# Kernel tuning notes

Measured on AMD Instinct MI355X. Metric: run time of the kernel, lower is better.

The kernel has to match this reference:

```python
"""Hybrid chunk-causal streaming-encoder trunk (interleaved token mixers).

Layer i uses token mixer (i mod 3): 0 = differential attention (NoPE, block-causal
chunk mask), 1 = S5 grouped complex-diagonal state space (ZOH, associative scan, GLU),
2 = multi-scale retention (chunkwise recurrent, rotary, per-head decay).
Every layer: x += mixer(rmsnorm(x)); x += sqrelu_mlp(rmsnorm(x)). Final rmsnorm.

Input  x: (BATCH, SEQ, D_MODEL) float32
Output  : (BATCH, SEQ, D_MODEL)
"""
import math
import jax, jax.numpy as jnp
from jax import lax

D_MODEL = 2048
BATCH = 4
SEQ = 4096
DEPTH = 4

CHUNK = 64
N_MIXERS = 3
EPS = 1e-6
DA_HEAD_DIM = 128
DA_HEADS = D_MODEL // (2 * DA_HEAD_DIM)
DA_VALUE_DIM = 2 * DA_HEAD_DIM
Q_BLOCK = 128
S5_GROUP = 16
S5_GROUPS = D_MODEL // S5_GROUP
S5_STATE = 64
S5_DT_MIN = 0.001
S5_DT_MAX = 0.1
RET_QK_DIM = 256
RET_HEADS = D_MODEL // RET_QK_DIM
RET_V_DIM = 2 * RET_QK_DIM
ROPE_BASE = 10000.0
D_FF = 4 * D_MODEL
N_A = (DEPTH + N_MIXERS - 1) // N_MIXERS
N_B = (DEPTH + N_MIXERS - 2) // N_MIXERS
N_C = DEPTH // N_MIXERS


F32 = jnp.float32


def rmsnorm(x, g):
    xf = x.astype(F32)
    y = xf * lax.rsqrt(jnp.mean(xf * xf, axis=-1, keepdims=True) + EPS)
    return (y * g.astype(F32)).astype(x.dtype)


def rotary(t, pos):
    half = t.shape[-1] // 2
    inv = 1.0 / (ROPE_BASE ** jnp.linspace(0.0, 1.0, half, dtype=F32))
    ang = pos[:, None] * inv[None, :]
    cos = jnp.cos(ang)[None, :, None, :]
    sin = jnp.sin(ang)[None, :, None, :]
    t1, t2 = t[..., :half], t[..., half:]
    return jnp.concatenate([t1 * cos - t2 * sin, t1 * sin + t2 * cos], axis=-1)


def diff_attention(h, w_in, lam_p, subln_g, w_out, lambda_init):
    B, S, D = h.shape
    q, k, v = jnp.split(h @ w_in, 3, axis=-1)
    q = q.reshape(B, S, DA_HEADS, 2, DA_HEAD_DIM).astype(F32) * DA_HEAD_DIM ** -0.5
    k = k.reshape(B, S, DA_HEADS, 2, DA_HEAD_DIM).astype(F32)
    v = v.reshape(B, S, DA_HEADS, DA_VALUE_DIM).astype(F32)
    lp = lam_p.astype(F32)
    lam = jnp.exp(jnp.sum(lp[0] * lp[1])) - jnp.exp(jnp.sum(lp[2] * lp[3])) + lambda_init
    n_blk = S // Q_BLOCK
    k_chunk = jnp.arange(S) // CHUNK
    q_blocks = q.reshape(B, n_blk, Q_BLOCK, DA_HEADS, 2, DA_HEAD_DIM).swapaxes(0, 1)

    def block(args):
        qb, bi = args
        q_chunk = (bi * Q_BLOCK + jnp.arange(Q_BLOCK)) // CHUNK
        mask = k_chunk[None, :] <= q_chunk[:, None]
        s = jnp.einsum('bqhtd,bkhtd->bhtqk', qb, k)
        p = jax.nn.softmax(jnp.where(mask, s, -jnp.inf), axis=-1)
        pd = p[:, :, 0] - lam * p[:, :, 1]
        return jnp.einsum('bhqk,bkhe->bqhe', pd, v)

    o = lax.map(block, (q_blocks, jnp.arange(n_blk)))
    o = o.swapaxes(0, 1).reshape(B, S, DA_HEADS, DA_VALUE_DIM)
    o = o * lax.rsqrt(jnp.mean(o * o, axis=-1, keepdims=True) + EPS)
    o = o * subln_g.astype(F32) * (1.0 - lambda_init)
    return o.reshape(B, S, D).astype(h.dtype) @ w_out


def _scan_combine(first, second):
    a1r, a1i, b1r, b1i = first
    a2r, a2i, b2r, b2i = second
    ar = a2r * a1r - a2i * a1i
    ai = a2r * a1i + a2i * a1r
    br = a2r * b1r - a2i * b1i + b2r
    bi = a2r * b1i + a2i * b1r + b2i
    return (ar, ai, br, bi)


def s5_mixer(h, a_re, a_im, log_dt, b_re, b_im, c_re, c_im, d_skip, w_glu):
    B, S, D = h.shape
    lam_re = a_re.astype(F32)
    lam_im = a_im.astype(F32)
    dt = jnp.exp(log_dt.astype(F32))[:, None]
    mag = jnp.exp(lam_re * dt)
    ab_re = mag * jnp.cos(lam_im * dt)
    ab_im = mag * jnp.sin(lam_im * dt)
    den = lam_re * lam_re + lam_im * lam_im
    nr, ni = ab_re - 1.0, ab_im
    coef_re = (nr * lam_re + ni * lam_im) / den
    coef_im = (ni * lam_re - nr * lam_im) / den
    br, bim = b_re.astype(F32), b_im.astype(F32)
    bb_re = coef_re[..., None] * br - coef_im[..., None] * bim
    bb_im = coef_re[..., None] * bim + coef_im[..., None] * br
    cr, ci = c_re.astype(F32), c_im.astype(F32)
    a_seq_re = jnp.broadcast_to(ab_re, (S, S5_GROUPS, S5_STATE))
    a_seq_im = jnp.broadcast_to(ab_im, (S, S5_GROUPS, S5_STATE))
    u = h.astype(F32).reshape(B, S, S5_GROUPS, S5_GROUP)

    def per_sequence(u_s):
        bu_re = jnp.einsum('sgc,gpc->sgp', u_s, bb_re)
        bu_im = jnp.einsum('sgc,gpc->sgp', u_s, bb_im)
        _, _, x_re, x_im = lax.associative_scan(
            _scan_combine, (a_seq_re, a_seq_im, bu_re, bu_im), axis=0)
        return jnp.einsum('sgp,gcp->sgc', x_re, cr) - jnp.einsum('sgp,gcp->sgc', x_im, ci)

    y = lax.map(per_sequence, u).reshape(B, S, D)
    y = y + d_skip.astype(F32) * h.astype(F32)
    g = jax.nn.gelu(y).astype(h.dtype)
    val, gate = jnp.split(g @ w_glu, 2, axis=-1)
    return val * jax.nn.sigmoid(gate)


def retention_mixer(h, w_in, w_out):
    B, S, D = h.shape
    proj = h @ w_in
    q, k, v, g = jnp.split(proj, [D, 2 * D, 4 * D], axis=-1)
    pos = jnp.arange(S, dtype=F32)
    q = rotary(q.reshape(B, S, RET_HEADS, RET_QK_DIM).astype(F32), pos)
    k = rotary(k.reshape(B, S, RET_HEADS, RET_QK_DIM).astype(F32), pos) * RET_QK_DIM ** -0.5
    v = v.reshape(B, S, RET_HEADS, RET_V_DIM).astype(F32)
    log_gamma = jnp.log(1.0 - jnp.exp2(-5.0 - jnp.arange(RET_HEADS, dtype=F32)))
    idx = jnp.arange(CHUNK, dtype=F32)
    intra_decay = jnp.exp(log_gamma[:, None, None] * jnp.abs(idx[:, None] - idx[None, :]))
    q_decay = jnp.exp(log_gamma[None, :] * (idx[:, None] + 1.0))
    k_decay = jnp.exp(log_gamma[None, :] * (CHUNK - 1.0 - idx[:, None]))
    chunk_decay = jnp.exp(log_gamma * CHUNK)
    n_ch = S // CHUNK

    def to_chunks(t):
        return t.reshape(B, n_ch, CHUNK, *t.shape[2:]).swapaxes(0, 1)

    def step(R, inp):
        qc, kc, vc = inp
        s = jnp.einsum('bnhd,bmhd->bhnm', qc, kc) * intra_decay
        o = jnp.einsum('bhnm,bmhe->bnhe', s, vc)
        o = o + jnp.einsum('bnhd,bhde->bnhe', qc * q_decay[..., None], R)
        R = R * chunk_decay[None, :, None, None] + jnp.einsum(
            'bmhd,bmhe->bhde', kc * k_decay[..., None], vc)
        return R, o

    R0 = jnp.zeros((B, RET_HEADS, RET_QK_DIM, RET_V_DIM), F32)
    _, o = lax.scan(step, R0, (to_chunks(q), to_chunks(k), to_chunks(v)))
    o = o.swapaxes(0, 1).reshape(B, S, RET_HEADS, RET_V_DIM)
    o = o * lax.rsqrt(jnp.mean(o * o, axis=-1, keepdims=True) + EPS)
    o = (jax.nn.silu(g.astype(F32)) * o.reshape(B, S, RET_HEADS * RET_V_DIM)).astype(h.dtype)
    return o @ w_out


def sqrelu_mlp(h, w1, w2):
    a = jax.nn.relu(h @ w1)
    return (a * a) @ w2


def setup_inputs(seed: int = 0) -> dict:
    key = jax.random.key(seed)
    ks = jax.random.split(key, 24)
    D = D_MODEL

    def w(k, shape, fan_in):
        return jax.random.normal(k, shape, F32) * fan_in ** -0.5

    def gain(k, shape):
        return 1.0 + 0.02 * jax.random.normal(k, shape, F32)

    G, P, C = S5_GROUPS, S5_STATE, S5_GROUP
    return {
        "x": jax.random.normal(ks[0], (BATCH, SEQ, D), F32),
        "norm_mix": gain(ks[1], (DEPTH, D)),
        "norm_mlp": gain(ks[2], (DEPTH, D)),
        "norm_final": gain(ks[3], (D,)),
        "a_w_in": w(ks[4], (N_A, D, 3 * D), D),
        "a_lambda": 0.1 * jax.random.normal(ks[5], (N_A, 4, DA_HEAD_DIM), F32),
        "a_subln": gain(ks[6], (N_A, DA_VALUE_DIM)),
        "a_w_out": w(ks[7], (N_A, D, D), D),
        "b_a_re": -0.5 + 0.01 * jax.random.normal(ks[8], (N_B, G, P), F32),
        "b_a_im": jnp.pi * jnp.arange(P, dtype=F32)[None, None, :]
                  + 0.01 * jax.random.normal(ks[9], (N_B, G, P), F32),
        "b_log_dt": jax.random.uniform(ks[10], (N_B, G), F32,
                                       math.log(S5_DT_MIN), math.log(S5_DT_MAX)),
        "b_b_re": w(ks[11], (N_B, G, P, C), 2 * C),
        "b_b_im": w(ks[12], (N_B, G, P, C), 2 * C),
        "b_c_re": w(ks[13], (N_B, G, C, P), 2 * P),
        "b_c_im": w(ks[14], (N_B, G, C, P), 2 * P),
        "b_d": jax.random.normal(ks[15], (N_B, D), F32),
        "b_w_glu": w(ks[16], (N_B, D, 2 * D), D),
        "c_w_in": w(ks[17], (N_C, D, 6 * D), D),
        "c_w_out": w(ks[18], (N_C, 2 * D, D), 2 * D),
        "mlp_w1": w(ks[19], (DEPTH, D, D_FF), D),
        "mlp_w2": w(ks[20], (DEPTH, D_FF, D), D_FF),
    }


def reference(x, norm_mix, norm_mlp, norm_final, a_w_in, a_lambda, a_subln, a_w_out,
              b_a_re, b_a_im, b_log_dt, b_b_re, b_b_im, b_c_re, b_c_im, b_d, b_w_glu,
              c_w_in, c_w_out, mlp_w1, mlp_w2):
    for i in range(DEPTH):
        kind = i % N_MIXERS
        j = i // N_MIXERS
        h = rmsnorm(x, norm_mix[i])
        if kind == 0:
            lambda_init = 0.8 - 0.6 * math.exp(-0.3 * i)
            mix = diff_attention(h, a_w_in[j], a_lambda[j], a_subln[j], a_w_out[j], lambda_init)
        elif kind == 1:
            mix = s5_mixer(h, b_a_re[j], b_a_im[j], b_log_dt[j], b_b_re[j], b_b_im[j],
                           b_c_re[j], b_c_im[j], b_d[j], b_w_glu[j])
        else:
            mix = retention_mixer(h, c_w_in[j], c_w_out[j])
        x = x + mix
        x = x + sqrelu_mlp(rmsnorm(x, norm_mlp[i]), mlp_w1[i], mlp_w2[i])
    return rmsnorm(x, norm_final)
```

## Files before the change

kernel.hip:

```cpp
#include <hip/hip_runtime.h>
#include <hip/hip_cooperative_groups.h>
#include <cstdio>
#include <cstdint>
namespace cg = cooperative_groups;

#define LAS __attribute__((address_space(3)))
typedef unsigned short bf16_t;
typedef short bf16x8 __attribute__((ext_vector_type(8)));
typedef short s16x4 __attribute__((ext_vector_type(4)));
typedef float f32x4 __attribute__((ext_vector_type(4)));
typedef float f32x2 __attribute__((ext_vector_type(2)));
typedef float f32x16 __attribute__((ext_vector_type(16)));
typedef unsigned u32x4 __attribute__((ext_vector_type(4)));
typedef unsigned u32x2 __attribute__((ext_vector_type(2)));

constexpr int T_ = 16384, D_ = 2048, S_ = 4096;
constexpr float EPS_ = 1e-6f;
constexpr int LDS_PHASE_BYTES = 156672;
constexpr int LDS_BYTES = LDS_PHASE_BYTES + 16;

constexpr size_t SZ_A_IN = 6144ull * 2048 * 2, SZ_A_OUT = 2048ull * 2048 * 2, SZ_W1 = 8192ull * 2048 * 2;
constexpr size_t OFF_WT_A_IN = 0;
constexpr size_t OFF_WT_A_OUT = OFF_WT_A_IN + 2 * SZ_A_IN;
constexpr size_t OFF_WT_GLU = OFF_WT_A_OUT + 2 * SZ_A_OUT;
// ... 509 lines not shown
        float* rssq = (float*)(ws + OFF_RSQP);
        for (int i = bid * 512 + tid; i < 64 * T_; i += G * 512) rssq[i] = 0.f;
    }
    {
        float* par = (float*)(ws + OFF_PAR);
        for (int i = bid * 512 + tid; i < PAR_N; i += G * 512) {
            float v;
            if (i < PAR_NFINAL) v = p.norm_mix[D_ + i];
            else if (i < PAR_LAM) v = p.norm_final[i - PAR_NFINAL];
            else if (i < PAR_SUBLN) v = p.a_lambda[i - PAR_LAM];
            else if (i < PAR_BD) v = p.a_subln[i - PAR_SUBLN];
            else v = p.b_d[i - PAR_BD];
            par[i] = v;
        }
    }
    {
        f32x2* rot = (f32x2*)(ws + OFF_ROT);
        for (int i = bid * 512 + tid; i < 4096 * 128; i += G * 512) {
            const int pos = i >> 7, j = i & 127;
            const double inv = exp(-9.210340371976184 * ((double)j / 127.0));
            float s, c; sincos_red((double)pos * inv, s, c);
            f32x2 v; v.x = c; v.y = s; rot[i] = v;
        }
    }
    {
        bf16_t* Bm = (bf16_t*)(ws + OFF_S5B); bf16_t* Cm = (bf16_t*)(ws + OFF_S5C); f32x2* AB = (f32x2*)(ws + OFF_S5AB);
        const float* gmix = p.norm_mix + 1 * D_;
        for (int i = bid * 512 + tid; i < 128 * 64; i += G * 512) {
            const int g = i >> 6, pp = i & 63;
            const float lre = p.b_a_re[i], lim = p.b_a_im[i];
            const float dt = __expf(p.b_log_dt[g]);
            const float mag = __expf(lre * dt);
            float sn, cs; sincos_red((double)lim * (double)dt, sn, cs);
            const float abr = mag * cs, abi = mag * sn;
            const float den = lre * lre + lim * lim;
            const float nr = abr - 1.0f, ni = abi;
            const float cr_ = (nr * lre + ni * lim) / den, ci_ = (ni * lre - nr * lim) / den;
            f32x2 ab; ab.x = abr; ab.y = abi; AB[i] = ab;
#pragma unroll
            for (int c = 0; c < 16; ++c) {
                const float br = p.b_b_re[(size_t)i * 16 + c], bi = p.b_b_im[(size_t)i * 16 + c];
                const float gm = gmix[g * 16 + c];
                Bm[((size_t)g * 128 + pp) * 16 + c] = f2bf((cr_ * br - ci_ * bi) * gm);
                Bm[((size_t)g * 128 + 64 + pp) * 16 + c] = f2bf((cr_ * bi + ci_ * br) * gm);
                Cm[((size_t)g * 16 + c) * 128 + pp] = f2bf(p.b_c_re[((size_t)g * 16 + c) * 64 + pp]);
                Cm[((size_t)g * 16 + c) * 128 + 64 + pp] = f2bf(-p.b_c_im[((size_t)g * 16 + c) * 64 + pp]);
            }
        }
    }
}

__device__ __forceinline__ void attn_phase(const Params& p, int j, float lambda_init, unsigned char* shm) {
    const int tid = otid(), wid = __builtin_amdgcn_readfirstlane(tid >> 6), lane = tid & 63, r32 = lane & 31, hi = lane >> 5;
    const bf16_t* qkv = (const bf16_t*)(p.ws + OFF_BIG);
    bf16_t* oa = (bf16_t*)(p.ws + OFF_OA);
    float* scr = (float*)(p.ws + OFF_ATT_SCR) + (size_t)obid() * 2 * 32768;
    float lam;
    { const float* lp = (const float*)(p.ws + OFF_PAR) + PAR_LAM + (size_t)j * 512;
      float a = lp[lane] * lp[128 + lane] + lp[64 + lane] * lp[192 + lane];
      float b = lp[256 + lane] * lp[384 + lane] + lp[320 + lane] * lp[448 + lane];
#pragma unroll
      for (int o = 32; o > 0; o >>= 1) { a += __shfl_xor(a, o); b += __shfl_xor(b, o); }
      lam = __expf(a) - __expf(b) + lambda_init; lam = __uint_as_float(__builtin_amdgcn_readfirstlane(__float_as_uint(lam))); }
    const float* sub = (const float*)(p.ws + OFF_PAR) + PAR_SUBLN + (size_t)j * 256;
    const int c = obid(); const int xcd = c & 7, jj = c >> 3;
    const int bh = xcd * 4 + (jj >> 3), pi = jj & 7;
    const int b = bh >> 3, h = bh & 7;
#pragma unroll 1
    for (int it = 0; it < 2; ++it) {
        const int qb = it == 0 ? (15 - pi) : pi;
        const int NT = 4 * qb + 4, ntw = 4 * qb + (wid >> 1) + 1;
        const size_t tok0 = (size_t)b * S_ + (size_t)qb * 256;
        f32x16 o[4];
#pragma unroll 1
        for (int ps = 0; ps < 4; ++ps) {
            const int e = ps >> 1, t = ps & 1;
            float* sc = scr + e * 32768;
            att::attn_body(qkv + tok0 * 6144 + h * 256 + t * 128, qkv + (size_t)b * S_ * 6144 + 2048 + h * 256 + t * 128,
                           qkv + (size_t)b * S_ * 6144 + 4096 + h * 256 + e * 128, NT, ntw, (char*)shm, o);
            if (t == 0) {
#pragma unroll
                for (int d = 0; d < 4; ++d)
#pragma unroll
                    for (int r = 0; r < 16; ++r) sc[tid * 64 + d * 16 + r] = o[d][r];
            } else {
#pragma unroll
                for (int d = 0; d < 4; ++d)
#pragma unroll
                    for (int r = 0; r < 16; ++r) { const float cv = sc[tid * 64 + d * 16 + r] - lam * o[d][r]; o[d][r] = cv; if (e == 0) sc[tid * 64 + d * 16 + r] = cv; }
            }
        }
        float ssq[16];
#pragma unroll
        for (int r = 0; r < 16; ++r) { float s = 0.f;
#pragma unroll
            for (int d = 0; d < 4; ++d) { const float c0 = scr[tid * 64 + d * 16 + r]; s += c0 * c0 + o[d][r] * o[d][r]; }
#pragma unroll
            for (int of = 16; of > 0; of >>= 1) s += __shfl_xor(s, of);
            ssq[r] = rsqrtf(s * (1.0f / 256.0f) + EPS_) * (1.0f - lambda_init); }
#pragma unroll
        for (int r = 0; r < 16; ++r) {
            const size_t row = tok0 + wid * 32 + att::crow(r, hi);
            bf16_t* op = oa + row * D_ + h * 256;
#pragma unroll
            for (int d = 0; d < 4; ++d) {
                const int col = d * 32 + r32;
                op[col] = f2bf(scr[tid * 64 + d * 16 + r] * ssq[r] * sub[col]);
                op[128 + col] = f2bf(o[d][r] * ssq[r] * sub[128 + col]);
            }
        }
    }
}

template <bool FINAL>
__device__ __forceinline__ void s5_phase(const Params& p, unsigned char* shm) {
    const int tid = otid(), wid = tid >> 6, lane = tid & 63, r32 = lane & 31, hi = lane >> 5, fr = lane & 15, fq = lane >> 4;
    const bf16_t* xb = (const bf16_t*)(p.ws + OFF_XB);
    const float* ss = (const float*)(p.ws + OFF_SSP) + (size_t)2 * 32 * T_;
    float* rsfin = (float*)(p.ws + OFF_RSFIN);
    const bf16_t* Bm = (const bf16_t*)(p.ws + OFF_S5B); const bf16_t* Cm = (const bf16_t*)(p.ws + OFF_S5C); const f32x2* AB = (const f32x2*)(p.ws + OFF_S5AB);
    f32x2* E = (f32x2*)(p.ws + OFF_BIG);
    bf16_t* gl = (bf16_t*)(p.ws + OFF_OA);
    bf16_t* Xs = (bf16_t*)shm + wid * (32 * 136);
    const float* gmix = (const float*)(p.ws + OFF_PAR) + PAR_GMIX; const float* dsk = (const float*)(p.ws + OFF_PAR) + PAR_BD;
    float* partL = (float*)(shm + 8 * 8704); float* rsL = partL + 512;
#pragma unroll 1
    for (int bc = obid(); bc < 256; bc += gridDim.x) {
      const int chunk = bc & 63, b = bc >> 6;
      const size_t t0 = (size_t)b * S_ + chunk * 64;
      __syncthreads();
      if (FINAL) { if (tid < 64) rsL[tid] = rsfin[t0 + tid]; }
      else {
          { const int row = tid & 63, part = tid >> 6; float a = 0.f;
#pragma unroll
            for (int k = 0; k < 4; ++k) a += ss[(size_t)(part * 4 + k) * T_ + t0 + row];
            partL[part * 64 + row] = a; }
          __syncthreads();
          if (tid < 64) { float tot = 0.f;
#pragma unroll
              for (int k = 0; k < 8; ++k) tot += partL[k * 64 + tid];
              const float r = rsqrtf(tot * (1.0f / D_) + EPS_); rsL[tid] = r; rsfin[t0 + tid] = r; }
      }
      __syncthreads();
#pragma unroll 1
      for (int goct = 0; goct < 16; ++goct) {
        const int g = goct * 8 + wid; const int pp = r32 + 32 * hi;
        const f32x2 ab = AB[g * 64 + pp];
        bf16x8 bfr[4];
#pragma unroll
        for (int nb = 0; nb < 4; ++nb) bfr[nb] = *(const bf16x8*)(Bm + ((size_t)g * 128 + nb * 32 + r32) * 16 + hi * 8);
        float xr = 0.f, xi = 0.f;
        bf16x8 cfr[4]; float gm4[4], ds4[4];
        if (FINAL) {
            float pr = ab.x, pi_ = ab.y;
#pragma unroll
            for (int s = 0; s < 6; ++s) { const float nr = pr * pr - pi_ * pi_, ni = 2.f * pr * pi_; pr = nr; pi_ = ni; }
            const f32x2* Ep = E + ((size_t)(b * 128 + g) * 64) * 64 + pp;
            for (int c2 = 0; c2 < chunk; c2 += 8) { f32x2 e8[8];
#pragma unroll
                for (int k = 0; k < 8; ++k) { const int ci = (c2 + k) < 63 ? (c2 + k) : 63; e8[k] = Ep[(size_t)ci * 64]; }
#pragma unroll
                for (int k = 0; k < 8; ++k) if (c2 + k < chunk) { const float nr = pr * xr - pi_ * xi + e8[k].x, ni = pr * xi + pi_ * xr + e8[k].y; xr = nr; xi = ni; } }
#pragma unroll
            for (int ks = 0; ks < 4; ++ks) cfr[ks] = *(const bf16x8*)(Cm + ((size_t)g * 16 + fr) * 128 + ks * 32 + fq * 8);
#pragma unroll
            for (int jx = 0; jx < 4; ++jx) { gm4[jx] = gmix[g * 16 + 4 * fq + jx]; ds4[jx] = dsk[g * 16 + 4 * fq + jx]; }
        }
#pragma unroll
        for (int half = 0; half < 2; ++half) {
            const size_t trow = t0 + half * 32 + r32;
            const float rs = rsL[half * 32 + r32];
            const u32x4 raw = *(const u32x4*)(xb + trow * D_ + g * 16 + hi * 8);
            u32x4 sc4;
            sc4.x = cvt_pk_bf16(bflo(raw.x) * rs, bfhi(raw.x) * rs); sc4.y = cvt_pk_bf16(bflo(raw.y) * rs, bfhi(raw.y) * rs);
            sc4.z = cvt_pk_bf16(bflo(raw.z) * rs, bfhi(raw.z) * rs); sc4.w = cvt_pk_bf16(bflo(raw.w) * rs, bfhi(raw.w) * rs);
            const bf16x8 afr = *reinterpret_cast<const bf16x8*>(&sc4);
            f32x16 c0 = __builtin_amdgcn_mfma_f32_32x32x16_bf16(afr, bfr[0], f32x16{}, 0, 0, 0);
            f32x16 c1 = __builtin_amdgcn_mfma_f32_32x32x16_bf16(afr, bfr[1], f32x16{}, 0, 0, 0);
            f32x16 c2 = __builtin_amdgcn_mfma_f32_32x32x16_bf16(afr, bfr[2], f32x16{}, 0, 0, 0);
            f32x16 c3 = __builtin_amdgcn_mfma_f32_32x32x16_bf16(afr, bfr[3], f32x16{}, 0, 0, 0);
#pragma unroll
            for (int i = 0; i < 16; ++i) {
                auto r0 = __builtin_amdgcn_permlane32_swap(__float_as_uint(c0[i]), __float_as_uint(c1[i]), false, false);
                c0[i] = __uint_as_float(r0[0]); c1[i] = __uint_as_float(r0[1]);
                auto r1 = __builtin_amdgcn_permlane32_swap(__float_as_uint(c2[i]), __float_as_uint(c3[i]), false, false);
                c2[i] = __uint_as_float(r1[0]); c3[i] = __uint_as_float(r1[1]);
            }
#pragma unroll
            for (int t = 0; t < 32; ++t) {
                const int q = t >> 3, s = t & 7, idx = 4 * q + (s & 3);
                const float bur = (s < 4) ? c0[idx] : c1[idx], bui = (s < 4) ? c2[idx] : c3[idx];
                const float nr = ab.x * xr - ab.y * xi + bur, ni = ab.x * xi + ab.y * xr + bui;
                xr = nr; xi = ni;
                if (FINAL) { Xs[t * 136 + pp] = f2bf(xr); Xs[t * 136 + 64 + pp] = f2bf(xi); }
            }
            if (FINAL) {
                asm volatile("s_waitcnt lgkmcnt(0)" ::: "memory");
#pragma unroll
                for (int m = 0; m < 2; ++m) {
                    f32x4 acc = {0.f, 0.f, 0.f, 0.f};
#pragma unroll
                    for (int ks = 0; ks < 4; ++ks) {
                        const bf16x8 xf = *(const bf16x8*)(Xs + (m * 16 + fr) * 136 + ks * 32 + fq * 8);
                        acc = __builtin_amdgcn_mfma_f32_16x16x32_bf16(cfr[ks], xf, acc, 0, 0, 0);
                    }
                    const size_t tr2 = t0 + half * 32 + m * 16 + fr;
                    const float rs2 = rsL[half * 32 + m * 16 + fr];
                    const u32x2 hx = *(const u32x2*)(xb + tr2 * D_ + g * 16 + 4 * fq);
                    const float h0 = bflo(hx.x) * rs2 * gm4[0], h1 = bfhi(hx.x) * rs2 * gm4[1], h2 = bflo(hx.y) * rs2 * gm4[2], h3 = bfhi(hx.y) * rs2 * gm4[3];
                    const float y0 = gelu_tanh(acc[0] + ds4[0] * h0), y1 = gelu_tanh(acc[1] + ds4[1] * h1), y2 = gelu_tanh(acc[2] + ds4[2] * h2), y3 = gelu_tanh(acc[3] + ds4[3] * h3);
                    u32x2 w; w.x = cvt_pk_bf16(y0, y1); w.y = cvt_pk_bf16(y2, y3);
                    *(u32x2*)(gl + tr2 * D_ + g * 16 + 4 * fq) = w;
                }
                asm volatile("s_waitcnt lgkmcnt(0)" ::: "memory");
            }
        }
        if (!FINAL) { f32x2 e; e.x = xr; e.y = xi; E[((size_t)(b * 128 + g) * 64 + chunk) * 64 + pp] = e; }
      }
    }
}

__device__ __forceinline__ void ret_phase(const Params& p, unsigned char* shm, float* rssq) {
    const int tid = otid(), wid = tid >> 6, lane = tid & 63, fr = lane & 15, fq = lane >> 4;
    const bf16_t* ret = (const bf16_t*)(p.ws + OFF_BIG);
    bf16_t* ao = (bf16_t*)(p.ws + OFF_OA);
    constexpr int QS = 264, TS = 72;
    bf16_t* Qs = (bf16_t*)shm; bf16_t* Ks = Qs + 64 * QS; bf16_t* KTs = Ks + 64 * QS; bf16_t* VTs = KTs + 256 * TS; bf16_t* Ss = VTs + 64 * TS; bf16_t* RTs = Ss + 64 * TS;
    const int c = obid(); const int xcd = c & 7, jj = c >> 3;
    const int bh = xcd * 4 + (jj >> 3), sl = jj & 7;
    const int b = bh >> 3, h = bh & 7;
    const float lg = logf(1.0f - exp2f(-5.0f - (float)h));
    const float cdec = __expf(lg * 64.0f);
    const int mi = wid >> 1, ni0 = 2 * (wid & 1);
    const float qdec = __expf(lg * (float)(16 * mi + fr + 1));
    float idec[2][4];
#pragma unroll
    for (int t = 0; t < 2; ++t)
#pragma unroll
        for (int j = 0; j < 4; ++j) { const int n = 16 * mi + fr, m = 16 * (ni0 + t) + 4 * fq + j; idec[t][j] = __expf(lg * (fabsf((float)(n - m)) - (float)(63 - m))); }
    f32x4 R[4][2];
#pragma unroll
    for (int a = 0; a < 4; ++a)
#pragma unroll
        for (int d = 0; d < 2; ++d) R[a][d] = (f32x4){0.f, 0.f, 0.f, 0.f};
    const size_t tokb = (size_t)b * S_;
    const bf16_t* qsrc = ret + (tokb + lane) * 12288 + h * 256 + wid * 32;
    const bf16_t* ksrc = qsrc + 2048;
    const bf16_t* vsrc = ret + (tokb + lane) * 12288 + 4096 + h * 512 + sl * 64 + wid * 8;
    u32x4 pq[4], pk[4], pv; u32x2 pg[2], cg2[2];
    const bf16_t* gsrc = ret + (tokb + 16 * mi + fr) * 12288 + 8192 + h * 512 + sl * 64 + 16 * ni0 + 4 * fq;
#pragma unroll
    for (int j = 0; j < 4; ++j) { pq[j] = *(const u32x4*)(qsrc + j * 8); pk[j] = *(const u32x4*)(ksrc + j * 8); }
    pv = *(const u32x4*)vsrc;
    pg[0] = *(const u32x2*)gsrc; pg[1] = *(const u32x2*)(gsrc + 16);
    for (int ch = 0; ch < 64; ++ch) {
        __syncthreads();
        cg2[0] = pg[0]; cg2[1] = pg[1];
#pragma unroll
        for (int j = 0; j < 4; ++j) {
            *(u32x4*)(Qs + lane * QS + wid * 32 + j * 8) = pq[j];
            *(u32x4*)(Ks + lane * QS + wid * 32 + j * 8) = pk[j];
            const unsigned kw[4] = {pk[j].x, pk[j].y, pk[j].z, pk[j].w};
#pragma unroll
            for (int i = 0; i < 4; ++i) {
                KTs[(wid * 32 + j * 8 + 2 * i) * TS + lane] = (bf16_t)(kw[i] & 0xffffu);
                KTs[(wid * 32 + j * 8 + 2 * i + 1) * TS + lane] = (bf16_t)(kw[i] >> 16);
            }
        }
        { const unsigned vw[4] = {pv.x, pv.y, pv.z, pv.w};
#pragma unroll
          for (int i = 0; i < 4; ++i) { VTs[(wid * 8 + 2 * i) * TS + lane] = (bf16_t)(vw[i] & 0xffffu); VTs[(wid * 8 + 2 * i + 1) * TS + lane] = (bf16_t)(vw[i] >> 16); } }
#pragma unroll
        for (int ei = 0; ei < 4; ++ei)
#pragma unroll
            for (int di = 0; di < 2; ++di) { u32x2 w; w.x = cvt_pk_bf16(R[ei][di][0], R[ei][di][1]); w.y = cvt_pk_bf16(R[ei][di][2], R[ei][di][3]);
                *(u32x2*)(RTs + (16 * ei + fr) * QS + wid * 32 + 16 * di + 4 * fq) = w; }
        if (ch + 1 < 64) {
            const size_t adv = (size_t)(ch + 1) * 64 * 12288;
#pragma unroll
            for (int j = 0; j < 4; ++j) { pq[j] = *(const u32x4*)(qsrc + adv + j * 8); pk[j] = *(const u32x4*)(ksrc + adv + j * 8); }
            pv = *(const u32x4*)(vsrc + adv);
            pg[0] = *(const u32x2*)(gsrc + adv); pg[1] = *(const u32x2*)(gsrc + adv + 16);
        }
        __syncthreads();
        bf16x8 qa[8];
        {
            f32x4 sacc[2] = {{0.f, 0.f, 0.f, 0.f}, {0.f, 0.f, 0.f, 0.f}};
#pragma unroll
            for (int ks = 0; ks < 8; ++ks) qa[ks] = *(const bf16x8*)(Qs + (16 * mi + fr) * QS + ks * 32 + fq * 8);
#pragma unroll
            for (int ks = 0; ks < 8; ++ks) {
#pragma unroll
                for (int t = 0; t < 2; ++t) { const bf16x8 bf = *(const bf16x8*)(Ks + (16 * (ni0 + t) + fr) * QS + ks * 32 + fq * 8);
                    sacc[t] = __builtin_amdgcn_mfma_f32_16x16x32_bf16(bf, qa[ks], sacc[t], 0, 0, 0); }
            }
#pragma unroll
            for (int t = 0; t < 2; ++t) { u32x2 w; w.x = cvt_pk_bf16(sacc[t][0] * idec[t][0], sacc[t][1] * idec[t][1]); w.y = cvt_pk_bf16(sacc[t][2] * idec[t][2], sacc[t][3] * idec[t][3]);
                *(u32x2*)(Ss + (16 * mi + fr) * TS + 16 * (ni0 + t) + 4 * fq) = w; }
        }
        __syncthreads();
        {
            f32x4 oi[2] = {{0.f, 0.f, 0.f, 0.f}, {0.f, 0.f, 0.f, 0.f}}, oc[2] = {{0.f, 0.f, 0.f, 0.f}, {0.f, 0.f, 0.f, 0.f}};
#pragma unroll
            for (int ks = 0; ks < 2; ++ks) {
                const bf16x8 af = *(const bf16x8*)(Ss + (16 * mi + fr) * TS + ks * 32 + fq * 8);
#pragma unroll
                for (int t = 0; t < 2; ++t) { const bf16x8 bf = *(const bf16x8*)(VTs + (16 * (ni0 + t) + fr) * TS + ks * 32 + fq * 8);
                    oi[t] = __builtin_amdgcn_mfma_f32_16x16x32_bf16(bf, af, oi[t], 0, 0, 0); }
            }
#pragma unroll
            for (int ks = 0; ks < 8; ++ks) {
#pragma unroll
                for (int t = 0; t < 2; ++t) { const bf16x8 bf = *(const bf16x8*)(RTs + (16 * (ni0 + t) + fr) * QS + ks * 32 + fq * 8);
                    oc[t] = __builtin_amdgcn_mfma_f32_16x16x32_bf16(bf, qa[ks], oc[t], 0, 0, 0); }
            }
            const size_t tok = tokb + (size_t)ch * 64 + 16 * mi + fr;
            float sq = 0.f;
#pragma unroll
            for (int t = 0; t < 2; ++t) {
                const int e = sl * 64 + 16 * (ni0 + t) + 4 * fq;
                const u32x2 gw = cg2[t];
                f32x4 ov = oi[t] + oc[t] * qdec;
                sq += ov[0] * ov[0] + ov[1] * ov[1] + ov[2] * ov[2] + ov[3] * ov[3];
                u32x2 w; w.x = cvt_pk_bf16(ov[0] * bflo(gw.x), ov[1] * bfhi(gw.x)); w.y = cvt_pk_bf16(ov[2] * bflo(gw.y), ov[3] * bfhi(gw.y));
                *(u32x2*)(ao + tok * 4096 + h * 512 + e) = w;
            }
            sq += __shfl_xor(sq, 16); sq += __shfl_xor(sq, 32);
            if (fq == 0) atomicAdd(rssq + (size_t)(sl * 4 + mi) * 0 + (size_t)sl * (T_ * 8) + tok * 8 + h, sq);
        }
#pragma unroll
        for (int ei = 0; ei < 4; ++ei)
#pragma unroll
            for (int di = 0; di < 2; ++di) R[ei][di] *= cdec;
#pragma unroll
        for (int ks = 0; ks < 2; ++ks) {
            bf16x8 bfk[2];
#pragma unroll
            for (int di = 0; di < 2; ++di) bfk[di] = *(const bf16x8*)(KTs + (wid * 32 + 16 * di + fr) * TS + ks * 32 + fq * 8);
#pragma unroll
            for (int ei = 0; ei < 4; ++ei) { const bf16x8 af = *(const bf16x8*)(VTs + (16 * ei + fr) * TS + ks * 32 + fq * 8);
#pragma unroll
                for (int di = 0; di < 2; ++di) R[ei][di] = __builtin_amdgcn_mfma_f32_16x16x32_bf16(bfk[di], af, R[ei][di], 0, 0, 0); }
        }
    }
}

__device__ __forceinline__ void ret2_phase(const Params& p) {
    bf16_t* ao = (bf16_t*)(p.ws + OFF_OA); const float* rssq = (const float*)(p.ws + OFF_RSQP);
    const size_t nvec = (size_t)T_ * 4096 / 8;
    for (size_t i = (size_t)obid() * 512 + otid(); i < nvec; i += (size_t)gridDim.x * 512) {
        const size_t t = i >> 9; const int hh = (int)((i & 511) >> 6);
        float rsum = 0.f;
#pragma unroll
        for (int sl = 0; sl < 8; ++sl) rsum += rssq[(size_t)sl * (T_ * 8) + t * 8 + hh];
        const float rs = rsqrtf(rsum * (1.0f / 512.0f) + EPS_);
        u32x4 w = *(u32x4*)(ao + i * 8);
        w.x = cvt_pk_bf16(bflo(w.x) * rs, bfhi(w.x) * rs); w.y = cvt_pk_bf16(bflo(w.y) * rs, bfhi(w.y) * rs);
        w.z = cvt_pk_bf16(bflo(w.z) * rs, bfhi(w.z) * rs); w.w = cvt_pk_bf16(bflo(w.w) * rs, bfhi(w.w) * rs);
        *(u32x4*)(ao + i * 8) = w;
    }
}

__device__ __forceinline__ void final_phase(const Params& p) {
    const float* ss = (const float*)(p.ws + OFF_SSP) + (size_t)8 * 32 * T_;
    const int tid = otid();
    const f32x4 g = *(const f32x4*)((const float*)(p.ws + OFF_PAR) + PAR_NFINAL + tid * 4);
    for (int row = obid(); row < T_; row += gridDim.x) {
        float ssum = ss[(size_t)(tid & 31) * T_ + row];
#pragma unroll
        for (int o = 16; o > 0; o >>= 1) ssum += __shfl_xor(ssum, o);
        const float rs = rsqrtf(ssum * (1.0f / D_) + EPS_);
        f32x4 v = *(f32x4*)(p.out + (size_t)row * D_ + tid * 4);
        v = v * rs * g;
        *(f32x4*)(p.out + (size_t)row * D_ + tid * 4) = v;
    }
}

enum { OP_PREP = 0, OP_A_IN, OP_ATTN, OP_A_OUT, OP_S5A, OP_S5C, OP_GLU, OP_C_IN, OP_RET, OP_RET2, OP_C_OUT, OP_W1, OP_W2, OP_FINAL };
#ifndef PHMASK
#define PHMASK 0xffff
#endif
#define PHON(b) ((PHMASK >> (b)) & 1)
constexpr int NPH = 23;
__device__ const unsigned char PROG_OP[NPH] = { OP_PREP,
    OP_A_IN, OP_ATTN, OP_A_OUT, OP_W1, OP_W2,
    OP_S5A, OP_S5C, OP_GLU, OP_W1, OP_W2,
    OP_C_IN, OP_RET, OP_RET2, OP_C_OUT, OP_W1, OP_W2,
    OP_A_IN, OP_ATTN, OP_A_OUT, OP_W1, OP_W2,
    OP_FINAL };
__device__ const unsigned char PROG_LAYER[NPH] = { 0, 0, 0, 0, 0, 0, 1, 1, 1, 1, 1, 2, 2, 2, 2, 2, 2, 3, 3, 3, 3, 3, 3 };

struct GemmDesc { unsigned long long a_off, b_off; int N, K, ss_idx, mode; };
#define GD_NONE {0, 0, 0, 0, 0, 0}
#define GD_A_IN(L)  {OFF_XB, OFF_WT_A_IN + (L / 3) * SZ_A_IN, 6144, 2048, 2 * L, 0}
#define GD_A_OUT(L) {OFF_OA, OFF_WT_A_OUT + (L / 3) * SZ_A_OUT, 2048, 2048, 2 * L + 1, 0}
#define GD_W1(L)    {OFF_XB, OFF_WT_W1 + L * SZ_W1, 8192, 2048, 2 * L + 1, 1}
#define GD_W2(L)    {OFF_BIG, OFF_WT_W2 + L * SZ_W1, 2048, 8192, 2 * L + 2, 0}
#define GD_GLU(L)   {OFF_OA, OFF_WT_GLU, 4096, 2048, 2 * L + 1, 1}
#define GD_C_IN(L)  {OFF_XB, OFF_WT_C_IN, 12288, 2048, 2 * L, 2}
#define GD_C_OUT(L) {OFF_OA, OFF_WT_C_OUT, 2048, 4096, 2 * L + 1, 0}
__device__ const GemmDesc GD[NPH] = { GD_NONE,
    GD_A_IN(0ull), GD_NONE, GD_A_OUT(0ull), GD_W1(0ull), GD_W2(0ull),
    GD_NONE, GD_NONE, GD_GLU(1ull), GD_W1(1ull), GD_W2(1ull),
    GD_C_IN(2ull), GD_NONE, GD_NONE, GD_C_OUT(2ull), GD_W1(2ull), GD_W2(2ull),
    GD_A_IN(3ull), GD_NONE, GD_A_OUT(3ull), GD_W1(3ull), GD_W2(3ull),
    GD_NONE };

#define XB_TMO      128
#define XB_XCNT(j)  (256  + 64 * (j))
#define XB_XSUB(j)  (1280 + 64 * (j))
#define XB_XGEN(j)  (2304 + 64 * (j))
#define XB_TOP      3328
#define XB_TOPGEN   3392
#define XCD_BAR_WORDS 3456
#define XB_SPIN_CAP (1u << 22)
__device__ __forceinline__ unsigned xb_ld(unsigned* p)              { return __hip_atomic_load(p, __ATOMIC_RELAXED, __HIP_MEMORY_SCOPE_AGENT); }
__device__ __forceinline__ unsigned xb_add(unsigned* p, unsigned v) { return __hip_atomic_fetch_add(p, v, __ATOMIC_RELAXED, __HIP_MEMORY_SCOPE_AGENT); }
__device__ __forceinline__ unsigned xb_xcc_id() { return (unsigned)__builtin_amdgcn_s_getreg((3 << 11) | 20) & 0xFu; }
#define XB_SPIN(cond, bar) do { unsigned _sp = 0; while (cond) { __builtin_amdgcn_s_sleep(1); \
    if ((++_sp & 255u) == 0u) { if (xb_ld(&(bar)[XB_TMO])) break; if (_sp > XB_SPIN_CAP) { atomicAdd(&(bar)[XB_TMO], 1u); break; } } } } while (0)
struct XcdBarrier { unsigned* bar; unsigned x; volatile LAS unsigned* st; };
__device__ __forceinline__ XcdBarrier xcd_barrier_post(unsigned* bar, volatile LAS unsigned* st) {
    XcdBarrier b; b.bar = bar; b.x = xb_xcc_id(); b.st = st;
    if (threadIdx.x == 0) (void)xb_add(&bar[XB_XCNT(b.x)], 1u);
    return b;
}
__device__ __forceinline__ void xcd_barrier_complete(unsigned* bar, unsigned x, unsigned& nloc, unsigned& nx) {
    const unsigned G = gridDim.x * gridDim.y * gridDim.z;
    unsigned sum, cnt, mine, sp = 0u;
    for (;;) {
        sum = 0u; cnt = 0u; mine = 0u;
#pragma unroll
        for (unsigned j = 0; j < 16; ++j) { const unsigned c = xb_ld(&bar[XB_XCNT(j)]); sum += c; cnt += (c > 0u) ? 1u : 0u; mine = (j == x) ? c : mine; }
        if (sum == G) break;
        __builtin_amdgcn_s_sleep(1);
        if ((++sp & 255u) == 0u) { if (xb_ld(&bar[XB_TMO])) break; if (sp > XB_SPIN_CAP) { atomicAdd(&bar[XB_TMO], 1u); break; } }
    }
    nloc = mine > 0u ? mine : 1u; nx = cnt > 0u ? cnt : 1u;
}
__device__ __forceinline__ void xcd_barrier(unsigned char* ws, unsigned char* shm) {
    XcdBarrier b; b.bar = (unsigned*)(ws + OFF_BAR); b.x = xb_xcc_id(); b.st = (volatile LAS unsigned*)((LAS unsigned char*)shm + LDS_PHASE_BYTES);
    asm volatile("s_waitcnt vmcnt(0) lgkmcnt(0)" ::: "memory");
    __syncthreads();
    if (threadIdx.x == 0) {
        unsigned* bar = b.bar;
        __builtin_amdgcn_s_waitcnt(0);
        unsigned nloc = b.st[0], nx = b.st[1];
        if (nloc == 0u) { xcd_barrier_complete(bar, b.x, nloc, nx); b.st[0] = nloc; b.st[1] = nx; }
        const unsigned old = xb_add(&bar[XB_XSUB(b.x)], 1u);
        const unsigned gen = old / nloc;
        if (old + 1u == (gen + 1u) * nloc) {
            __builtin_amdgcn_fence(__ATOMIC_RELEASE, "agent");
            asm volatile("s_waitcnt vmcnt(0)" ::: "memory");
            const unsigned og = xb_add(&bar[XB_TOP], 1u);
            const unsigned tg = og / nx;
            if (og + 1u == (tg + 1u) * nx) xb_add(&bar[XB_TOPGEN], 1u);
            else XB_SPIN(xb_ld(&bar[XB_TOPGEN]) == tg, bar);
            __builtin_amdgcn_fence(__ATOMIC_ACQUIRE, "agent");
            xb_add(&bar[XB_XGEN(b.x)], 1u);
            asm volatile("s_waitcnt vmcnt(0)" ::: "memory");
        } else {
            XB_SPIN(xb_ld(&bar[XB_XGEN(b.x)]) == gen, bar);
            __builtin_amdgcn_fence(__ATOMIC_ACQUIRE, "agent");
            asm volatile("s_waitcnt vmcnt(0)" ::: "memory");
        }
    }
    __syncthreads();
}
__device__ __forceinline__ void gsync_cg(cg::grid_group& grid) {
    asm volatile("s_waitcnt vmcnt(0) lgkmcnt(0)" ::: "memory");
    grid.sync();
    __builtin_amdgcn_fence(__ATOMIC_ACQUIRE, "agent");
    asm volatile("s_waitcnt vmcnt(0) lgkmcnt(0)" ::: "memory");
}

__global__ void __launch_bounds__(512, 2) fwd_megakernel(Params p, int ph_lo, int ph_hi) {
    extern __shared__ __attribute__((aligned(16))) unsigned char shm[];
    cg::grid_group grid = cg::this_grid();
    volatile LAS unsigned* xst = (volatile LAS unsigned*)((LAS unsigned char*)shm + LDS_PHASE_BYTES);
    if (threadIdx.x == 0) { xst[0] = 0u; xst[1] = 0u; }
    __syncthreads();
    (void)xcd_barrier_post((unsigned*)(p.ws + OFF_BAR), xst);
#ifndef DUPMASK
#define DUPMASK 0
#endif
    if (PHON(0) && ph_lo == 0) {
#pragma unroll 1
        for (int rp_ = 0; rp_ < ((DUPMASK & 1) ? 2 : 1); ++rp_) { prep_phase(p, shm); if (ph_hi > 1) gsync_cg(grid); } }
    for (int ph = (ph_lo < 1 ? 1 : ph_lo); ph < ph_hi; ++ph) {
        const int op = PROG_OP[ph], L = PROG_LAYER[ph];
        const int nrep_ = ((DUPMASK >> op) & 1) ? 2 : 1;
#pragma unroll 1
        for (int rp_ = 0; rp_ < nrep_; ++rp_) {
        unsigned char* ws = p.ws; asm volatile("" : "+s"(ws));
        float* ssb = (float*)(ws + OFF_SSP);
        if (PHON(1) && (op == OP_A_IN || op == OP_C_IN || op == OP_W1)) {
            const GemmDesc gd = GD[ph];
            pg8::Gemm g; g.A = (const bf16_t*)(ws + gd.a_off); g.Bt = (const bf16_t*)(ws + gd.b_off); g.M = T_; g.N = gd.N; g.K = gd.K;
            pg8::EpiBf E; E.rot = (const f32x2*)(ws + OFF_ROT); E.O = (bf16_t*)(ws + OFF_BIG); E.ldc = gd.N; E.mode = gd.mode; E.ss = ssb + (size_t)gd.ss_idx * 32 * T_;
            pg8::StaticOrder S; S.init(g.M, g.N, (int)gridDim.x, obid());
            {
                float* lrs = (float*)(shm + pg8::STAGE_BYTES); const int tid2 = otid();
                int nun = 0; { pg8::Unit uu; while (nun < 24 && S.next(nun, uu)) ++nun; }
                for (int j = tid2; j < nun * 256; j += 512) { pg8::Unit uu; S.next(j >> 8, uu);
                    const float* sp = E.ss + (size_t)uu.pm * 256 + (j & 255); float a = 0.f;
#pragma unroll 8
                    for (int sl = 0; sl < 32; ++sl) a += sp[(size_t)sl * T_];
                    lrs[j] = rsqrtf(a * (1.0f / D_) + EPS_); }
                __syncthreads();
            }
            pg8::gemm_phase<pg8::EpiBf, pg8::StaticOrder>((LAS unsigned char*)shm, g, S, E);
        } else if (PHON(2) && (op == OP_A_OUT || op == OP_GLU || op == OP_C_OUT || op == OP_W2)) {
            const GemmDesc gd = GD[ph];
            pg8::Gemm g; g.A = (const bf16_t*)(ws + gd.a_off); g.Bt = (const bf16_t*)(ws + gd.b_off); g.M = T_; g.N = gd.N; g.K = gd.K;
            pg8::EpiRes E; E.xout = p.out; E.xb = (bf16_t*)(ws + OFF_XB); E.glu = gd.mode; E.xin = p.out; E.ssn = ssb + (size_t)gd.ss_idx * 32 * T_;
            pg8::StaticOrder S; S.init(g.M, g.N, (int)gridDim.x, obid());
            pg8::gemm_phase<pg8::EpiRes, pg8::StaticOrder>((LAS unsigned char*)shm, g, S, E);
        } else if (PHON(3) && op == OP_ATTN) {
            const float li = 0.8f - 0.6f * expf(-0.3f * (float)L);
            attn_phase(p, L / 3, li, shm);
        } else if (PHON(4) && op == OP_S5A) {
            s5_phase<false>(p, shm);
        } else if (PHON(5) && op == OP_S5C) {
            s5_phase<true>(p, shm);
        } else if (PHON(6) && op == OP_RET) {
            ret_phase(p, shm, (float*)(ws + (rp_ == 0 ? OFF_RSQP : OFF_XB)));
        } else if (PHON(7) && op == OP_RET2) {
            ret2_phase(p);
        } else if (PHON(8) && op == OP_FINAL) {
            final_phase(p);
        }
        if (ph + 1 < ph_hi || rp_ + 1 < nrep_) xcd_barrier(ws, shm);
        }
    }
}

extern "C" void kernel_launch(void* const* d_in, const int* in_sizes, int n_in, void* d_out, int out_size, void* d_ws, size_t ws_size, hipStream_t stream) {
    static int grid_blocks = 0;
    if (grid_blocks == 0) {
        if (n_in != 21 || out_size != T_ * D_ || ws_size < WS_NEED) { fprintf(stderr, "kernel_launch: unexpected shapes n_in %d out %d ws %zu (need %zu)\n", n_in, out_size, ws_size, (size_t)WS_NEED); grid_blocks = -1; return; }
        int dev = 0, cus = 0, per_cu = 0;
        hipGetDevice(&dev);
        hipDeviceGetAttribute(&cus, hipDeviceAttributeMultiprocessorCount, dev);
        if (hipFuncSetAttribute((const void*)fwd_megakernel, hipFuncAttributeMaxDynamicSharedMemorySize, LDS_BYTES) != hipSuccess) { fprintf(stderr, "kernel_launch: hipFuncSetAttribute failed\n"); grid_blocks = -1; return; }
        hipOccupancyMaxActiveBlocksPerMultiprocessor(&per_cu, (const void*)fwd_megakernel, 512, LDS_BYTES);
        (void)hipGetLastError();
        if (per_cu < 1) per_cu = 1;
        grid_blocks = cus * 1;
        if (grid_blocks != 256) fprintf(stderr, "kernel_launch: note: %d CUs (kernel tuned for 256)\n", cus);
    }
    if (grid_blocks < 0) return;
    (void)hipMemsetAsync((unsigned char*)d_ws + OFF_BAR, 0, XCD_BAR_WORDS * 4, stream);
    Params p{};
    const float** pp = (const float**)&p;
    for (int i = 0; i < 21; ++i) pp[i] = (const float*)d_in[i];
    p.out = (float*)d_out; p.ws = (unsigned char*)d_ws;
#ifndef DBG_LO
#define DBG_LO 0
#endif
#ifndef DBG_HI
#define DBG_HI NPH
#endif
    int lo = DBG_LO, hi = DBG_HI;
    void* args[] = {&p, &lo, &hi};
    hipError_t e = hipLaunchCooperativeKernel((const void*)fwd_megakernel, dim3(grid_blocks), dim3(512), args, LDS_BYTES, stream);
    if (e != hipSuccess) fprintf(stderr, "cooperative launch failed: %s (grid %d)\n", hipGetErrorString(e), grid_blocks);
}
```

Baseline: 9.385 ms.

## Add separate S5 chunk-carry scan phase instead of per-chunk quadratic prefix recompute

Before, each block of the final S5 pass recomputed the carry-in state by walking over all earlier chunk end-states, so total work grew quadratically with the number of chunks. A new grid-wide phase now runs one sequential scan per (batch, group, state) lane over the 64 chunks and rewrites the buffer in place with exclusive prefix states. The final pass then loads its carry-in with a single read. This costs an extra phase and a grid barrier, and the scan phase uses only 128 threads per block.

New measurement: 9.333 ms. About the same (-0.6%).

```diff
diff --git a/kernel.hip b/kernel.hip
--- a/kernel.hip
+++ b/kernel.hip
@@ -685,15 +685,7 @@
         float xr = 0.f, xi = 0.f;
         bf16x8 cfr[4]; float gm4[4], ds4[4];
         if (FINAL) {
-            float pr = ab.x, pi_ = ab.y;
-#pragma unroll
-            for (int s = 0; s < 6; ++s) { const float nr = pr * pr - pi_ * pi_, ni = 2.f * pr * pi_; pr = nr; pi_ = ni; }
-            const f32x2* Ep = E + ((size_t)(b * 128 + g) * 64) * 64 + pp;
-            for (int c2 = 0; c2 < chunk; c2 += 8) { f32x2 e8[8];
-#pragma unroll
-                for (int k = 0; k < 8; ++k) { const int ci = (c2 + k) < 63 ? (c2 + k) : 63; e8[k] = Ep[(size_t)ci * 64]; }
-#pragma unroll
-                for (int k = 0; k < 8; ++k) if (c2 + k < chunk) { const float nr = pr * xr - pi_ * xi + e8[k].x, ni = pr * xi + pi_ * xr + e8[k].y; xr = nr; xi = ni; } }
+            { const f32x2 cin = E[((size_t)(b * 128 + g) * 64 + chunk) * 64 + pp]; xr = cin.x; xi = cin.y; }
 #pragma unroll
             for (int ks = 0; ks < 4; ++ks) cfr[ks] = *(const bf16x8*)(Cm + ((size_t)g * 16 + fr) * 128 + ks * 32 + fq * 8);
 #pragma unroll
@@ -750,6 +742,30 @@
         }
         if (!FINAL) { f32x2 e; e.x = xr; e.y = xi; E[((size_t)(b * 128 + g) * 64 + chunk) * 64 + pp] = e; }
       }
+    }
+}
+
+__device__ __forceinline__ void s5_scan_phase(const Params& p) {
+    const int tid = otid(), bid = obid();
+    if (tid >= 128) return;
+    f32x2* E = (f32x2*)(p.ws + OFF_BIG); const f32x2* AB = (const f32x2*)(p.ws + OFF_S5AB);
+    for (int seq = bid * 128 + tid; seq < 4 * 128 * 64; seq += gridDim.x * 128) {
+        const int pp = seq & 63, bg = seq >> 6, g = bg & 127;
+        const f32x2 ab = AB[g * 64 + pp];
+        float pr = ab.x, pi_ = ab.y;
+#pragma unroll
+        for (int k = 0; k < 6; ++k) { const float nr = pr * pr - pi_ * pi_, ni = 2.f * pr * pi_; pr = nr; pi_ = ni; }
+        f32x2* Ep = E + (size_t)bg * 64 * 64 + pp;
+        float xr = 0.f, xi = 0.f;
+#pragma unroll 1
+        for (int c0 = 0; c0 < 64; c0 += 16) {
+            f32x2 e[16];
+#pragma unroll
+            for (int k = 0; k < 16; ++k) e[k] = Ep[(size_t)(c0 + k) * 64];
+#pragma unroll
+            for (int k = 0; k < 16; ++k) { f32x2 x; x.x = xr; x.y = xi; Ep[(size_t)(c0 + k) * 64] = x;
+                const float nr = pr * xr - pi_ * xi + e[k].x, ni = pr * xi + pi_ * xr + e[k].y; xr = nr; xi = ni; }
+        }
     }
 }
 
@@ -909,19 +925,19 @@
     }
 }
 
-enum { OP_PREP = 0, OP_A_IN, OP_ATTN, OP_A_OUT, OP_S5A, OP_S5C, OP_GLU, OP_C_IN, OP_RET, OP_RET2, OP_C_OUT, OP_W1, OP_W2, OP_FINAL };
+enum { OP_PREP = 0, OP_A_IN, OP_ATTN, OP_A_OUT, OP_S5A, OP_S5C, OP_GLU, OP_C_IN, OP_RET, OP_RET2, OP_C_OUT, OP_W1, OP_W2, OP_FINAL, OP_S5B };
 #ifndef PHMASK
 #define PHMASK 0xffff
 #endif
 #define PHON(b) ((PHMASK >> (b)) & 1)
-constexpr int NPH = 23;
+constexpr int NPH = 24;
 __device__ const unsigned char PROG_OP[NPH] = { OP_PREP,
     OP_A_IN, OP_ATTN, OP_A_OUT, OP_W1, OP_W2,
-    OP_S5A, OP_S5C, OP_GLU, OP_W1, OP_W2,
+    OP_S5A, OP_S5B, OP_S5C, OP_GLU, OP_W1, OP_W2,
     OP_C_IN, OP_RET, OP_RET2, OP_C_OUT, OP_W1, OP_W2,
     OP_A_IN, OP_ATTN, OP_A_OUT, OP_W1, OP_W2,
     OP_FINAL };
-__device__ const unsigned char PROG_LAYER[NPH] = { 0, 0, 0, 0, 0, 0, 1, 1, 1, 1, 1, 2, 2, 2, 2, 2, 2, 3, 3, 3, 3, 3, 3 };
+__device__ const unsigned char PROG_LAYER[NPH] = { 0, 0, 0, 0, 0, 0, 1, 1, 1, 1, 1, 1, 2, 2, 2, 2, 2, 2, 3, 3, 3, 3, 3, 3 };
 
 struct GemmDesc { unsigned long long a_off, b_off; int N, K, ss_idx, mode; };
 #define GD_NONE {0, 0, 0, 0, 0, 0}
@@ -934,7 +950,7 @@
 #define GD_C_OUT(L) {OFF_OA, OFF_WT_C_OUT, 2048, 4096, 2 * L + 1, 0}
 __device__ const GemmDesc GD[NPH] = { GD_NONE,
     GD_A_IN(0ull), GD_NONE, GD_A_OUT(0ull), GD_W1(0ull), GD_W2(0ull),
-    GD_NONE, GD_NONE, GD_GLU(1ull), GD_W1(1ull), GD_W2(1ull),
+    GD_NONE, GD_NONE, GD_NONE, GD_GLU(1ull), GD_W1(1ull), GD_W2(1ull),
     GD_C_IN(2ull), GD_NONE, GD_NONE, GD_C_OUT(2ull), GD_W1(2ull), GD_W2(2ull),
     GD_A_IN(3ull), GD_NONE, GD_A_OUT(3ull), GD_W1(3ull), GD_W2(3ull),
     GD_NONE };
@@ -1054,6 +1070,8 @@
             attn_phase(p, L / 3, li, shm);
         } else if (PHON(4) && op == OP_S5A) {
             s5_phase<false>(p, shm);
+        } else if (PHON(4) && op == OP_S5B) {
+            s5_scan_phase(p);
         } else if (PHON(5) && op == OP_S5C) {
             s5_phase<true>(p, shm);
         } else if (PHON(6) && op == OP_RET) {
```
